# Optimization experiments

Hardware: AMD Instinct MI355X
Metric: run time of the kernel (lower is better)

Reference implementation:

```python
import math
import jax, jax.numpy as jnp
from jax import lax
import numpy as np

D_MODEL = 1024
BATCH = 4
SEQ = 4096
DEPTH = 1
DEC_BATCH = 4
DEC_SEQ = 8192

ATTN_GROUPS = ((128, 1), (512, 4), (2048, 16))
N_GROUPS = 3
ATTN_HEADS_PER_GROUP = 8
ATTN_HEAD_DIM = 64
ATTN_WIDTH = N_GROUPS * ATTN_HEADS_PER_GROUP * ATTN_HEAD_DIM
ATTN_OUT_WIDTH = ATTN_HEADS_PER_GROUP * ATTN_HEAD_DIM
HALF_TAPS = ATTN_GROUPS[0][0] // (2 * ATTN_GROUPS[0][1])
ATTN_BLOCK = HALF_TAPS
ALIBI_SLOPES = tuple(2.0 ** (-8.0 * (j + 1) / ATTN_HEADS_PER_GROUP) for j in range(ATTN_HEADS_PER_GROUP))

HGRN_EXPAND = 128
HGRN_HEADS = D_MODEL // HGRN_EXPAND
HGRN_KEY_DIM = HGRN_EXPAND
HGRN_VAL_DIM = D_MODEL // HGRN_HEADS
HGRN_KEY_WIDTH = HGRN_HEADS * HGRN_KEY_DIM
HGRN_WIDTH = HGRN_HEADS * HGRN_VAL_DIM
HGRN_CHUNK = 64

D_FF = 2816
RMS_EPS = 1e-6
NEG_INF = -1e30

IN_SIZES = (ATTN_WIDTH, ATTN_WIDTH, ATTN_WIDTH,
            HGRN_KEY_WIDTH, HGRN_KEY_WIDTH, HGRN_KEY_WIDTH,
            HGRN_WIDTH, HGRN_WIDTH, D_MODEL, D_MODEL)
IN_WIDTH = sum(IN_SIZES)
IN_SPLITS = tuple(int(v) for v in np.cumsum(IN_SIZES)[:-1])


def rms_norm(x, g):
    xf = x.astype(jnp.float32)
    y = xf * lax.rsqrt(jnp.mean(xf * xf, axis=-1, keepdims=True) + RMS_EPS)
    return (y * g.astype(jnp.float32)).astype(x.dtype)


def swiglu(x, w_gu, w_down):
    a, b = jnp.split(x @ w_gu, 2, axis=-1)
    return (jax.nn.silu(a) * b) @ w_down


def dilated_window_attn(q, k, v, dilation, slopes):
    B, S, H, E = q.shape
    f32 = jnp.float32
    L = S // dilation
    nb = -(-L // ATTN_BLOCK)
    Lp = nb * ATTN_BLOCK

    def to_sub(t):
        return t.reshape(B, L, dilation, H, E).transpose(0, 2, 1, 3, 4).astype(f32)

    qs = jnp.pad(to_sub(q), ((0, 0), (0, 0), (0, Lp - L), (0, 0), (0, 0)))
    pad_kv = ((0, 0), (0, 0), (ATTN_BLOCK, Lp - L + ATTN_BLOCK), (0, 0), (0, 0))
    ks = jnp.pad(to_sub(k), pad_kv)
    vs = jnp.pad(to_sub(v), pad_kv)

    def band(t):
        return jnp.concatenate(
            [t[:, :, j * ATTN_BLOCK: j * ATTN_BLOCK + Lp].reshape(B, dilation, nb, ATTN_BLOCK, H, E)
             for j in range(3)], axis=3)

    qb = qs.reshape(B, dilation, nb, ATTN_BLOCK, H, E)
    kb, vb = band(ks), band(vs)
    s = jnp.einsum('bdnqhe,bdnkhe->bdnhqk', qb, kb) * (1.0 / math.sqrt(E))

    qi = jnp.arange(ATTN_BLOCK)
    kj = jnp.arange(3 * ATTN_BLOCK) - ATTN_BLOCK
    rel = kj[None, :] - qi[:, None]
    key_pos = jnp.arange(nb)[:, None] * ATTN_BLOCK + kj[None, :]
    valid = (jnp.abs(rel) <= HALF_TAPS)[None] & ((key_pos >= 0) & (key_pos < L))[:, None, :]
    bias = -(slopes * dilation)[:, None, None] * jnp.abs(rel).astype(f32)[None]
    s = jnp.where(valid[:, None], s + bias[None], NEG_INF)

    m = jnp.max(s, axis=-1, keepdims=True)
    p = jnp.exp(s - m)
    den = jnp.sum(p, axis=-1, keepdims=True)
    o = jnp.einsum('bdnhqk,bdnkhe->bdnqhe', p / den, vb)
    lse = (m + jnp.log(den))[..., 0]

    o = o.reshape(B, dilation, Lp, H, E)[:, :, :L].transpose(0, 2, 1, 3, 4).reshape(B, S, H, E)
    lse = lse.transpose(0, 1, 2, 4, 3).reshape(B, dilation, Lp, H)[:, :, :L]
    lse = lse.transpose(0, 2, 1, 3).reshape(B, S, H)
    return o, lse


def dilated_mixture_attention(a_q, a_k, a_v):
    B, S, _ = a_q.shape
    shp = (B, S, N_GROUPS, ATTN_HEADS_PER_GROUP, ATTN_HEAD_DIM)
    q, k, v = a_q.reshape(shp), a_k.reshape(shp), a_v.reshape(shp)
    slopes = jnp.asarray(ALIBI_SLOPES, jnp.float32)
    outs, lses = [], []
    for g, (_, dil) in enumerate(ATTN_GROUPS):
        o, lse = dilated_window_attn(q[:, :, g], k[:, :, g], v[:, :, g], dil, slopes)
        outs.append(o)
        lses.append(lse)
    w = jax.nn.softmax(jnp.stack(lses, axis=0), axis=0)
    o = jnp.sum(w[..., None] * jnp.stack(outs, axis=0), axis=0)
    return o.reshape(B, S, ATTN_OUT_WIDTH).astype(a_q.dtype)


def hgrn2_chunk_scan(q, k, log_f, v):
    B, S, H, K = q.shape
    V = v.shape[-1]
    C = HGRN_CHUNK
    nc = S // C

    def chunks(t):
        return t.reshape(B, nc, C, H, t.shape[-1]).transpose(1, 0, 3, 2, 4)

    qc, kc, gc, vc = chunks(q), chunks(k), chunks(log_f), chunks(v)
    b = jnp.cumsum(gc, axis=3)
    b_last = b[:, :, :, -1:]
    q_t = qc * jnp.exp(b)
    k_t = kc * jnp.exp(-b)
    k_end = kc * jnp.exp(b_last - b)
    causal = jnp.tril(jnp.ones((C, C), dtype=bool))
    A = jnp.where(causal, jnp.einsum('nbhtk,nbhsk->nbhts', q_t, k_t), 0.0)
    o_intra = jnp.einsum('nbhts,nbhsv->nbhtv', A, vc)

    def step(state, inp):
        q_i, k_i, v_i, dec = inp
        o = jnp.einsum('bhtk,bhkv->bhtv', q_i, state)
        state = state * dec[:, :, 0, :, None] + jnp.einsum('bhsk,bhsv->bhkv', k_i, v_i)
        return state, o

    state0 = jnp.zeros((B, H, K, V), jnp.float32)
    _, o_inter = lax.scan(step, state0, (q_t, k_end, vc, jnp.exp(b_last)))
    o = o_intra + o_inter
    return o.transpose(1, 0, 3, 2, 4).reshape(B, S, H, V)


def hgrn2_bidirectional(hq, hf_f, hf_b, hi, hg, lb_f, lb_b, norm_g):
    B, S, _ = hq.shape
    f32 = jnp.float32
    kshape = (B, S, HGRN_HEADS, HGRN_KEY_DIM)
    q = jax.nn.silu(hq.astype(f32)).reshape(kshape)
    v = hi.astype(f32).reshape(B, S, HGRN_HEADS, HGRN_VAL_DIM)

    def gates(raw, lb):
        f = lb + (1.0 - lb) * jax.nn.sigmoid(raw.astype(f32))
        return (1.0 - f).reshape(kshape), jnp.log(f).reshape(kshape)

    k_f, lf_f = gates(hf_f, lb_f)
    k_b, lf_b = gates(hf_b, lb_b)
    rev = lambda t: jnp.flip(t, axis=1)
    o = hgrn2_chunk_scan(q, k_f, lf_f, v) + rev(hgrn2_chunk_scan(rev(q), rev(k_b), rev(lf_b), rev(v)))
    o = o * lax.rsqrt(jnp.mean(o * o, axis=-1, keepdims=True) + RMS_EPS)
    o = o.reshape(B, S, HGRN_WIDTH) * norm_g.astype(f32) * jax.nn.silu(hg.astype(f32))
    return o.astype(hq.dtype)


def encoder_layer(x, l, ffn1_norm, ffn1_w_gu, ffn1_w_down, mix_norm, w_in,
                  hgrn_lb_fwd, hgrn_lb_bwd, hgrn_norm, w_branch_a, w_branch_b, w_out,
                  ffn2_norm, ffn2_w_gu, ffn2_w_down):
    x = x + 0.5 * swiglu(rms_norm(x, ffn1_norm[l]), ffn1_w_gu[l], ffn1_w_down[l])
    h = rms_norm(x, mix_norm[l])
    proj = h @ w_in[l]
    a_q, a_k, a_v, h_q, h_ff, h_fb, h_i, h_g, g_a, g_b = jnp.split(proj, IN_SPLITS, axis=-1)
    ya = dilated_mixture_attention(a_q, a_k, a_v)
    lb_f = jnp.cumsum(jax.nn.softmax(hgrn_lb_fwd.astype(jnp.float32), axis=0), axis=0)[l]
    lb_b = jnp.cumsum(jax.nn.softmax(hgrn_lb_bwd.astype(jnp.float32), axis=0), axis=0)[l]
    yb = hgrn2_bidirectional(h_q, h_ff, h_fb, h_i, h_g, lb_f, lb_b, hgrn_norm[l])
    merged = jax.nn.sigmoid(g_a) * (ya @ w_branch_a[l]) + jax.nn.sigmoid(g_b) * (yb @ w_branch_b[l])
    x = x + merged @ w_out[l]
    x = x + 0.5 * swiglu(rms_norm(x, ffn2_norm[l]), ffn2_w_gu[l], ffn2_w_down[l])
    return x


def setup_inputs(seed: int = 0) -> dict:
    key = jax.random.key(seed)
    ks = jax.random.split(key, 20)
    f32 = jnp.float32
    nrm = lambda k, shape, fan_in: jax.random.normal(k, shape, f32) * (fan_in ** -0.5)
    gain = lambda k, shape: 1.0 + 0.01 * jax.random.normal(k, shape, f32)
    return {
        "x_prompt": jax.random.normal(ks[0], (BATCH, SEQ, D_MODEL), f32),
        "x_sample": jax.random.normal(ks[1], (DEC_BATCH, DEC_SEQ, D_MODEL), f32),
        "ffn1_norm": gain(ks[2], (DEPTH, D_MODEL)),
        "ffn1_w_gu": nrm(ks[3], (DEPTH, D_MODEL, 2 * D_FF), D_MODEL),
        "ffn1_w_down": nrm(ks[4], (DEPTH, D_FF, D_MODEL), D_FF),
        "mix_norm": gain(ks[5], (DEPTH, D_MODEL)),
        "w_in": nrm(ks[6], (DEPTH, D_MODEL, IN_WIDTH), D_MODEL),
        "hgrn_lb_fwd": 0.1 * jax.random.normal(ks[7], (DEPTH + 1, HGRN_KEY_WIDTH), f32),
        "hgrn_lb_bwd": 0.1 * jax.random.normal(ks[8], (DEPTH + 1, HGRN_KEY_WIDTH), f32),
        "hgrn_norm": gain(ks[9], (DEPTH, HGRN_WIDTH)),
        "w_branch_a": nrm(ks[10], (DEPTH, ATTN_OUT_WIDTH, D_MODEL), ATTN_OUT_WIDTH),
        "w_branch_b": nrm(ks[11], (DEPTH, HGRN_WIDTH, D_MODEL), HGRN_WIDTH),
        "w_out": nrm(ks[12], (DEPTH, D_MODEL, D_MODEL), D_MODEL),
        "ffn2_norm": gain(ks[13], (DEPTH, D_MODEL)),
        "ffn2_w_gu": nrm(ks[14], (DEPTH, D_MODEL, 2 * D_FF), D_MODEL),
        "ffn2_w_down": nrm(ks[15], (DEPTH, D_FF, D_MODEL), D_FF),
        "final_norm": gain(ks[16], (D_MODEL,)),
    }


def reference(x_prompt, x_sample, ffn1_norm, ffn1_w_gu, ffn1_w_down, mix_norm, w_in,
              hgrn_lb_fwd, hgrn_lb_bwd, hgrn_norm, w_branch_a, w_branch_b, w_out,
              ffn2_norm, ffn2_w_gu, ffn2_w_down, final_norm):
    def trunk(x):
        for l in range(DEPTH):
            x = encoder_layer(x, l, ffn1_norm, ffn1_w_gu, ffn1_w_down, mix_norm, w_in,
                              hgrn_lb_fwd, hgrn_lb_bwd, hgrn_norm, w_branch_a, w_branch_b, w_out,
                              ffn2_norm, ffn2_w_gu, ffn2_w_down)
        return rms_norm(x, final_norm)

    y_prompt = trunk(x_prompt)
    y_sample = trunk(x_sample)
    return (y_prompt, y_sample)
```

## Files before the change

### kernel.hip

```cpp
#include <hip/hip_runtime.h>
#include <hip/hip_cooperative_groups.h>
#include <cstdio>
#include <cstdint>
#include <cstring>
namespace cg = cooperative_groups;
__device__ __forceinline__ int opq_tid() { int t = threadIdx.x; asm volatile("" : "+v"(t)); return t; }
__device__ __forceinline__ int opq_bid() { int b = blockIdx.x; asm volatile("" : "+s"(b)); return b; }
namespace pg8 {
#define PG8_LAS __attribute__((address_space(3)))
typedef unsigned short bf16_t;
typedef short bf16x8 __attribute__((ext_vector_type(8)));
typedef float f32x4 __attribute__((ext_vector_type(4)));
typedef unsigned u32x4 __attribute__((ext_vector_type(4)));
constexpr int BM = 256, BK = 64, HALF = 128, HTB = HALF * BK * 2  , STAGE_BYTES = 8 * HTB, NXCD = 8, WGM = 8;

__host__ __device__ __forceinline__ int lds_byte(int r, int c) { const int st = (r >> 4) * 2 + (c >> 5), rr = r & 15, cc = c & 31, ob = rr * 64 + cc * 2; return st * 1024 + (ob ^ (((ob >> 9) & 1) << 5)); }
__host__ __device__ __forceinline__ void stage_rc(int b, int& R, int& C) { const int st = b / 1024, sb = b % 1024, swz = sb ^ (((sb >> 9) & 1) << 5); R = (st >> 1) * 16 + swz / 64; C = (st & 1) * 32 + (swz % 64) / 2; }
__host__ __device__ __forceinline__ int perm32(int rho) { const int n = rho >> 4, i = rho & 15; return 8 * (i >> 2) + 4 * n + (i & 3); }

struct Unit { int pm, pn; };
struct Gemm { const bf16_t* A; const bf16_t* Bt; int M, N, K; };

struct StaticOrder {
    int nM, nN, nwg, G, c;
// ... 116 lines not shown
DI unsigned pk2(float lo, float hi) { unsigned r; asm volatile("v_cvt_pk_bf16_f32 %0, %1, %2" : "=v"(r) : "v"(lo), "v"(hi)); return r; }
DI float bflo(unsigned u) { return __uint_as_float(u << 16); }
DI float bfhi(unsigned u) { return __uint_as_float(u & 0xffff0000u); }
DI float bf1(bf16_t b) { return __uint_as_float(((unsigned)b) << 16); }
DI float sigm(float x) { return __builtin_amdgcn_rcpf(1.0f + __expf(-x)); }
DI float wave_sum(float v) {
#pragma unroll
  for (int o = 1; o < 64; o <<= 1) v += __shfl_xor(v, o);
  return v;
}
DI float wave_max(float v) {
#pragma unroll
  for (int o = 1; o < 64; o <<= 1) v = fmaxf(v, __shfl_xor(v, o));
  return v;
}

DI float ss16(const float* p) { const f32x4 a = *(const f32x4*)p, b = *(const f32x4*)(p + 4), c = *(const f32x4*)(p + 8), d = *(const f32x4*)(p + 12);
  return ((a[0] + a[1]) + (a[2] + a[3])) + ((b[0] + b[1]) + (b[2] + b[3])) + ((c[0] + c[1]) + (c[2] + c[3])) + ((d[0] + d[1]) + (d[2] + d[3])); }
enum { M_SWIGLU = 0, M_BF16S = 1, M_RESID = 2, M_MUL = 3, M_FMA = 4 };

struct EpiP {
  int mode, sig, split_tiles, ldo;
  const float* ss; bf16_t* ob; size_t split_stride;
  float* of; const float* r0; const float* r1; float alpha; int pad; float* ss_out;
  const bf16_t* sg; const float* tmp;
};
struct Epi {
  static constexpr bool PERM = false, AFTER_DRAIN = false;
  const PG8_LAS EpiP* lp;
  __device__ __forceinline__ void operator()(const f32x4 (&acc)[2][2][4][2], const pg8::Unit& u, int wr, int wc, int fr, int fq) const {
    const int mode = lp->mode, sig = lp->sig, split_tiles = lp->split_tiles, ldo = lp->ldo;
    const float* ss = lp->ss; bf16_t* ob = lp->ob; const size_t split_stride = lp->split_stride;
    float* of = lp->of; const float* r0 = lp->r0; const float* r1 = lp->r1; const float alpha = lp->alpha; float* ss_out = lp->ss_out;
    const bf16_t* sg = lp->sg; const float* tmp = lp->tmp;
    const int rowb = u.pm * 256 + wr * 64 + fr;
    if (mode == M_SWIGLU) {
#pragma unroll
      for (int ai = 0; ai < 2; ++ai)
#pragma unroll
        for (int m = 0; m < 4; ++m) {
          const int row = rowb + ai * 128 + m * 16;
          const float rs = rsqrtf(ss16(ss + (size_t)row * 16) * (1.0f / 1024.0f) + EPS);
          float h[8];
#pragma unroll
          for (int n = 0; n < 2; ++n)
#pragma unroll
            for (int j = 0; j < 4; ++j) { const float a = acc[ai][0][m][n][j] * rs, b = acc[ai][1][m][n][j] * rs; h[n * 4 + j] = a * sigm(a) * b; }
          u32x4 w; w.x = pk2(h[0], h[1]); w.y = pk2(h[2], h[3]); w.z = pk2(h[4], h[5]); w.w = pk2(h[6], h[7]);
          *(u32x4*)(ob + (size_t)row * FF + u.pn * 128 + wc * 32 + fq * 8) = w;
        }
    } else if (mode == M_BF16S) {
      int pn = u.pn; bf16_t* base = ob;
      if (split_tiles) { const int t = pn / split_tiles; base += (size_t)t * split_stride; pn -= t * split_tiles; }
#pragma unroll
      for (int ai = 0; ai < 2; ++ai)
#pragma unroll
        for (int m = 0; m < 4; ++m) {
          const int row = rowb + ai * 128 + m * 16;
          const float rs = rsqrtf(ss16(ss + (size_t)row * 16) * (1.0f / 1024.0f) + EPS);
#pragma unroll
          for (int bj = 0; bj < 2; ++bj) {
            float v[8];
#pragma unroll
            for (int n = 0; n < 2; ++n)
#pragma unroll
              for (int j = 0; j < 4; ++j) { float x = acc[ai][bj][m][n][j] * rs; if (sig) x = sigm(x); v[n * 4 + j] = x; }
            u32x4 w; w.x = pk2(v[0], v[1]); w.y = pk2(v[2], v[3]); w.z = pk2(v[4], v[5]); w.w = pk2(v[6], v[7]);
            *(u32x4*)(base + (size_t)row * ldo + pn * 256 + bj * 128 + wc * 32 + fq * 8) = w;
          }
        }
    } else if (mode == M_RESID) {
#pragma unroll
      for (int ai = 0; ai < 2; ++ai)
#pragma unroll
        for (int m = 0; m < 4; ++m) {
          const int row = rowb + ai * 128 + m * 16;
          const float* rp = row < TP ? r0 + (size_t)row * D : r1 + (size_t)(row - TP) * D;
          float s2 = 0.f;
#pragma unroll
          for (int bj = 0; bj < 2; ++bj)
#pragma unroll
            for (int n = 0; n < 2; ++n) {
              const int c0 = u.pn * 256 + bj * 128 + wc * 32 + n * 16 + fq * 4;
              const f32x4 r = *(const f32x4*)(rp + c0);
              const f32x4 o = r + alpha * acc[ai][bj][m][n];
              *(f32x4*)(of + (size_t)row * D + c0) = o;
              if (ob) { u32x2 w; w.x = pk2(o[0], o[1]); w.y = pk2(o[2], o[3]); *(u32x2*)(ob + (size_t)row * D + c0) = w; }
              s2 += (o[0] * o[0] + o[1] * o[1]) + (o[2] * o[2] + o[3] * o[3]);
            }
// ... 9 lines not shown
#pragma unroll
          for (int bj = 0; bj < 2; ++bj)
#pragma unroll
            for (int n = 0; n < 2; ++n) {
              const int c0 = u.pn * 256 + bj * 128 + wc * 32 + n * 16 + fq * 4;
              const u32x2 g2 = *(const u32x2*)(sg + (size_t)row * D + c0);
              f32x4 gv; gv[0] = bflo(g2.x); gv[1] = bfhi(g2.x); gv[2] = bflo(g2.y); gv[3] = bfhi(g2.y);
              if (mode == M_MUL) {
                *(f32x4*)(of + (size_t)row * D + c0) = gv * acc[ai][bj][m][n];
              } else {
                const f32x4 t4 = *(const f32x4*)(tmp + (size_t)row * D + c0);
                const f32x4 o = t4 + gv * acc[ai][bj][m][n];
                u32x2 w; w.x = pk2(o[0], o[1]); w.y = pk2(o[2], o[3]); *(u32x2*)(ob + (size_t)row * D + c0) = w;
              }
            }
        }
    }
  }
};

constexpr size_t SZ_WGU = (size_t)2 * FF * D * 2, SZ_WD = (size_t)D * FF * 2, SZ_WIN = (size_t)NIN * D * 2;
constexpr size_t OFF_WGU1 = 0, OFF_WD1 = OFF_WGU1 + SZ_WGU, OFF_WGU2 = OFF_WD1 + SZ_WD, OFF_WD2 = OFF_WGU2 + SZ_WGU, OFF_WIN = OFF_WD2 + SZ_WD;
constexpr size_t OFF_WA = OFF_WIN + SZ_WIN, OFF_WB = OFF_WA + (size_t)D * 512 * 2, OFF_WO = OFF_WB + (size_t)D * D * 2, OFF_XB = OFF_WO + (size_t)D * D * 2;
constexpr size_t OFF_SS = OFF_XB + (size_t)T * D * 2, OFF_CTR = OFF_SS + (size_t)4 * T * 16 * 4, OFF_BIG = OFF_CTR + 256;
constexpr size_t B_ACT = 0, B_PROJH = 0, B_OFB = (size_t)T * 4096 * 2, B_HG = 0, B_YB = (size_t)T * D * 2, B_QKV = B_YB + (size_t)T * D * 2;
constexpr size_t B_OG = B_QKV + (size_t)THALF * 4608 * 2, B_LSE = B_OG + (size_t)3 * T * 512 * 2, B_YA = 0, B_SGA = B_QKV, B_SGB = B_SGA + (size_t)T * D * 2, B_TMP = B_SGB + (size_t)T * D * 2;
constexpr size_t WS_NEED = OFF_BIG + B_TMP + (size_t)T * D * 4;

struct PhaseDesc { int type, M, N, K; const bf16_t* A; const bf16_t* Bt; EpiP e; };
struct Params {
  const float* in[17];
  float* out; unsigned char* ws;
  PhaseDesc ph[18];
};

enum { MAP_NAT = 0, MAP_P32 = 1, MAP_GU = 2 };
DI int srccol(int map, int np) {
  if (map == MAP_NAT) return np;
  if (map == MAP_P32) return (np & ~31) + pg8::perm32(np & 31);
  const int pn = np >> 8, w = np & 255, bj = w >> 7, wc = (w & 127) >> 5, n = (w & 31) >> 4, fq = (w & 15) >> 2, j = w & 3;
  return bj * FF + 128 * pn + 32 * wc + 8 * fq + 4 * n + j;
}
DI void transpose_item(const float* W, int K, int Nsrc, const float* gain, bf16_t* WT, int map, float* scr, int item, int nblk, int lane) {
  const int kb = item / nblk, nb = item % nblk, k0 = 64 * kb, n0 = 32 * nb;
  const int sc = srccol(map, n0 + (lane & 31));
#pragma unroll 8
  for (int i = 0; i < 32; ++i) { const int kk = 2 * i + (lane >> 5); scr[kk * 33 + (lane & 31)] = W[(size_t)(k0 + kk) * Nsrc + sc]; }
  asm volatile("s_waitcnt lgkmcnt(0)" ::: "memory");
  const int c = lane & 7;
  float g8[8];
#pragma unroll
  for (int e = 0; e < 8; ++e) g8[e] = gain ? gain[k0 + 8 * c + e] : 1.0f;
#pragma unroll
  for (int j = 0; j < 4; ++j) {
    const int n = (lane >> 3) + 8 * j; const float* s = scr + (8 * c) * 33 + n;
    u32x4 o; o.x = pk2(s[0 * 33] * g8[0], s[1 * 33] * g8[1]); o.y = pk2(s[2 * 33] * g8[2], s[3 * 33] * g8[3]);
    o.z = pk2(s[4 * 33] * g8[4], s[5 * 33] * g8[5]); o.w = pk2(s[6 * 33] * g8[6], s[7 * 33] * g8[7]);
    *(u32x4*)(WT + (size_t)(n0 + n) * K + k0 + 8 * c) = o;
  }
  asm volatile("s_waitcnt lgkmcnt(0)" ::: "memory");
}

DI void prep_phase(const Params& p, unsigned char* shm) {
  const int tid = opq_tid(), wid = tid >> 6, lane = tid & 63;
  const int bid = opq_bid(); const int gw = bid * 8 + wid, NGW = gridDim.x * 8;
  unsigned char* ws = p.ws;
  if (bid == 0 && tid < 64) ((unsigned*)(ws + OFF_CTR))[tid] = 0u;
  { float* ss0 = (float*)(ws + OFF_SS); bf16_t* xb = (bf16_t*)(ws + OFF_XB);
    for (int row = gw; row < T; row += NGW) {
      const float* xr = row < TP ? p.in[0] + (size_t)row * D : p.in[1] + (size_t)(row - TP) * D;
      f32x4 v[4]; float s = 0.f;
#pragma unroll
      for (int j = 0; j < 4; ++j) { v[j] = *(const f32x4*)(xr + 4 * lane + 256 * j); s += (v[j][0] * v[j][0] + v[j][1] * v[j][1]) + (v[j][2] * v[j][2] + v[j][3] * v[j][3]); }
      s = wave_sum(s);
      if (lane < 16) ss0[(size_t)row * 16 + lane] = lane == 0 ? s : 0.f;
#pragma unroll
      for (int j = 0; j < 4; ++j) { u32x2 w; w.x = pk2(v[j][0], v[j][1]); w.y = pk2(v[j][2], v[j][3]); *(u32x2*)(xb + (size_t)row * D + 4 * lane + 256 * j) = w; }
    } }
  float* scr = (float*)(shm + wid * 8704);
  for (int wsel = 0; wsel < 8; ++wsel) {
    const float* W; const float* gain = nullptr; bf16_t* WT; int K, Nsrc, Nd, map;
    switch (wsel) {
      case 0: W = p.in[3]; gain = p.in[2]; WT = (bf16_t*)(ws + OFF_WGU1); K = D; Nsrc = 2 * FF; Nd = 2 * FF; map = MAP_GU; break;
      case 1: W = p.in[4]; WT = (bf16_t*)(ws + OFF_WD1); K = FF; Nsrc = D; Nd = D; map = MAP_NAT; break;
      case 2: W = p.in[6]; gain = p.in[5]; WT = (bf16_t*)(ws + OFF_WIN); K = D; Nsrc = NIN; Nd = NIN; map = MAP_P32; break;
      case 3: W = p.in[10]; WT = (bf16_t*)(ws + OFF_WA); K = 512; Nsrc = D; Nd = D; map = MAP_NAT; break;
      case 4: W = p.in[11]; WT = (bf16_t*)(ws + OFF_WB); K = D; Nsrc = D; Nd = D; map = MAP_NAT; break;
      case 5: W = p.in[12]; WT = (bf16_t*)(ws + OFF_WO); K = D; Nsrc = D; Nd = D; map = MAP_NAT; break;
      case 6: W = p.in[14]; gain = p.in[13]; WT = (bf16_t*)(ws + OFF_WGU2); K = D; Nsrc = 2 * FF; Nd = 2 * FF; map = MAP_GU; break;
      default: W = p.in[15]; WT = (bf16_t*)(ws + OFF_WD2); K = FF; Nsrc = D; Nd = D; map = MAP_NAT; break;
// ... 141 lines not shown
          if (pb != 0.f) { const int pos = t + d * (tl + 64 * r - 64); o += pb * bf1(vb[(size_t)(s0 + pos) * 4608]); }
        }
      }
    }
    ya[(size_t)row * 512 + j * 64 + lane] = (bf16_t)(pk2(o / l, 0.f) & 0xffffu);
  }
}


typedef float f32x16 __attribute__((ext_vector_type(16)));
typedef short s16x4 __attribute__((ext_vector_type(4)));
typedef __bf16 bf16v2_t __attribute__((ext_vector_type(2)));
typedef float f32v2_t __attribute__((ext_vector_type(2)));
DI unsigned pk2c(float a, float b) { f32v2_t v = {a, b}; bf16v2_t r = __builtin_convertvector(v, bf16v2_t); return __builtin_bit_cast(unsigned, r); }
#define MFMA32(a, b, c) __builtin_amdgcn_mfma_f32_32x32x16_bf16((a), (b), (c), 0, 0, 0)
DI int crow(int i, int h) { return (i & 3) + 8 * (i >> 2) + 4 * h; }
DI void tr_read4(unsigned a0, unsigned a1, unsigned a2, unsigned a3, s16x4& r0, s16x4& r1, s16x4& r2, s16x4& r3) {
  asm volatile("ds_read_b64_tr_b16 %0, %4\n\tds_read_b64_tr_b16 %1, %5\n\tds_read_b64_tr_b16 %2, %6\n\tds_read_b64_tr_b16 %3, %7\n\ts_waitcnt lgkmcnt(0)"
               : "=&v"(r0), "=&v"(r1), "=&v"(r2), "=&v"(r3) : "v"(a0), "v"(a1), "v"(a2), "v"(a3) : "memory");
}
constexpr int AROW = 144;
constexpr int AV_OFF = 384 * AROW;

DI void attn_phase(const Params& p, int half, unsigned char* shm) {
  const int tid = opq_tid(), wid = tid >> 6, lane = tid & 63, bid = opq_bid();
  const int q32 = lane & 31, h = lane >> 5;
  const bf16_t* qkv = (const bf16_t*)(p.ws + OFF_BIG + B_QKV);
  bf16_t* og = (bf16_t*)(p.ws + OFF_BIG + B_OG);
  float* ml = (float*)(p.ws + OFF_BIG + B_LSE);
  const unsigned lbase = (unsigned)(size_t)(PG8_LAS unsigned char*)shm;
  for (int unit = bid; unit < 2304; unit += (int)gridDim.x) {
    const int g = unit / 768, rem = unit % 768, j = rem & 7, cidx = rem >> 3;
    const int d = g == 0 ? 1 : (g == 1 ? 4 : 16);
    int seq_row0, S, w;
    if (half == 0) { if (cidx < 64) { seq_row0 = (cidx >> 4) * 4096; S = 4096; w = cidx & 15; } else { seq_row0 = TP; S = 8192; w = cidx - 64; } }
    else { seq_row0 = TP + (1 + (cidx >> 5)) * 8192; S = 8192; w = cidx & 31; }
    const int r = w % d, c = w / d, L = S / d;
    const int lrow0 = seq_row0 - half * THALF;
    const int ki0 = 256 * c - 64;
    const size_t colq = (size_t)g * 512 + j * 64;
    __syncthreads();
#pragma unroll
    for (int it = 0; it < 6; ++it) {
      const int idx = tid + 512 * it, slot = idx >> 3, ch = idx & 7, ki = ki0 + slot;
      u32x4 kv = {0u, 0u, 0u, 0u}, vv = {0u, 0u, 0u, 0u};
      if (ki >= 0 && ki < L) { const bf16_t* rp = qkv + (size_t)(lrow0 + r + d * ki) * 4608 + colq + ch * 8; kv = *(const u32x4*)(rp + 1536); vv = *(const u32x4*)(rp + 3072); }
      *(u32x4*)(shm + slot * AROW + ch * 16) = kv; *(u32x4*)(shm + AV_OFF + slot * AROW + ch * 16) = vv;
    }
    pg8::bf16x8 qf[4];
    { const bf16_t* qp = qkv + (size_t)(lrow0 + r + d * (256 * c + 32 * wid + q32)) * 4608 + colq + 8 * h;
#pragma unroll
      for (int ks = 0; ks < 4; ++ks) qf[ks] = *(const pg8::bf16x8*)(qp + 16 * ks); }
    __syncthreads();
    f32x16 st[5];
#pragma unroll
    for (int kt = 0; kt < 5; ++kt) {
#pragma unroll
      for (int i = 0; i < 16; ++i) st[kt][i] = 0.f;
#pragma unroll
      for (int ks = 0; ks < 4; ++ks) {
        const pg8::bf16x8 kf = *(const pg8::bf16x8*)(shm + (32 * wid + 32 * kt + q32) * AROW + (16 * ks + 8 * h) * 2);
        st[kt] = MFMA32(kf, qf[ks], st[kt]);
      }
    }
    const float slope_d = exp2f(-(float)(j + 1)) * (float)d;
    int hu = h, qu = q32; asm volatile("" : "+v"(hu), "+v"(qu));
    float m = -1e30f;
#pragma unroll
    for (int kt = 0; kt < 5; ++kt)
#pragma unroll
      for (int i = 0; i < 16; ++i) {
        const int rel = 32 * kt + crow(i, hu) - qu - 64; const int ki = ki0 + 32 * wid + 32 * kt + crow(i, hu);
        const int arel = rel < 0 ? -rel : rel;
        const bool valid = arel <= 64 && ki >= 0 && ki < L;
        const float s = valid ? st[kt][i] * 0.125f - slope_d * (float)arel : -1e30f;
        st[kt][i] = s; m = fmaxf(m, s);
// ... 15 lines not shown
#pragma unroll
    for (int kt = 0; kt < 5; ++kt)
#pragma unroll
      for (int s2 = 0; s2 < 2; ++s2) {
        u32x4 pw; pw.x = pk2c(st[kt][8 * s2 + 0], st[kt][8 * s2 + 1]); pw.y = pk2c(st[kt][8 * s2 + 2], st[kt][8 * s2 + 3]);
        pw.z = pk2c(st[kt][8 * s2 + 4], st[kt][8 * s2 + 5]); pw.w = pk2c(st[kt][8 * s2 + 6], st[kt][8 * s2 + 7]);
        const pg8::bf16x8 pa = __builtin_bit_cast(pg8::bf16x8, pw);
        const unsigned a = vaddr0 + (32 * kt + 16 * s2) * AROW;
        s16x4 lo0, hi0, lo1, hi1;
        tr_read4(a, a + 8 * AROW, a + 64, a + 8 * AROW + 64, lo0, hi0, lo1, hi1);
        const pg8::bf16x8 v0 = __builtin_shufflevector(lo0, hi0, 0, 1, 2, 3, 4, 5, 6, 7), v1 = __builtin_shufflevector(lo1, hi1, 0, 1, 2, 3, 4, 5, 6, 7);
        o[0] = MFMA32(pa, v0, o[0]); o[1] = MFMA32(pa, v1, o[1]);
      }
    const int rowq0 = half * THALF + lrow0 + r + d * (256 * c + 32 * wid);
#pragma unroll
    for (int et = 0; et < 2; ++et)
#pragma unroll
      for (int i = 0; i < 16; ++i) {
        const int row = rowq0 + d * crow(i, h);
        og[((size_t)g * T + row) * 512 + j * 64 + 32 * et + q32] = (bf16_t)(pk2c(o[et][i], 0.f) & 0xffffu);
      }
    if (h == 0) { const int row = rowq0 + d * q32; f32v2_t v = {m, l}; *(f32v2_t*)(ml + (((size_t)g * T + row) * 8 + j) * 2) = v; }
  }
}


DI void tr_read2(unsigned a0, unsigned a1, s16x4& r0, s16x4& r1) {
  asm volatile("ds_read_b64_tr_b16 %0, %2\n\tds_read_b64_tr_b16 %1, %3\n\ts_waitcnt lgkmcnt(0)" : "=&v"(r0), "=&v"(r1) : "v"(a0), "v"(a1) : "memory");
}
constexpr int HP = 272;
constexpr int H_QT = 0, H_KT = 64 * HP, H_KE = 2 * 64 * HP, H_VV = 3 * 64 * HP, H_ST = H_VV + 64 * AROW, H_DEC = H_ST + 64 * HP, H_GG = H_DEC + 512;
DI void hgrn_phase(const Params& p, unsigned char* shm) {
  const int chain = opq_bid();
  if (chain >= 256) return;
  const int tid = opq_tid(), wid = tid >> 6, lane = tid & 63;
  const int vh = chain & 1, dir = (chain >> 1) & 1, head = (chain >> 2) & 7, seq = chain >> 5;
  const int slen = seq < 4 ? 4096 : 8192, row0 = seq < 4 ? seq * 4096 : TP + (seq - 4) * 8192, nchunks = slen >> 6;
  const bf16_t* pj = (const bf16_t*)(p.ws + OFF_BIG + B_PROJH);
  bf16_t* od = (bf16_t*)(p.ws + OFF_BIG + B_OFB) + (size_t)dir * T * D;
  const float* lbw = dir ? p.in[8] : p.in[7];
  const unsigned lbase = (unsigned)(size_t)(PG8_LAS unsigned char*)shm;
  const int c2 = 2 * lane;
  const float lb0 = 1.0f / (1.0f + __expf(lbw[D + head * 128 + c2] - lbw[head * 128 + c2]));
  const float lb1 = 1.0f / (1.0f + __expf(lbw[D + head * 128 + c2 + 1] - lbw[head * 128 + c2 + 1]));
  for (int i = tid; i < 64 * HP / 4; i += 512) ((unsigned*)(shm + H_ST))[i] = 0u;
  f32x16 Sacc[2];
#pragma unroll
  for (int b = 0; b < 2; ++b)
#pragma unroll
    for (int i = 0; i < 16; ++i) Sacc[b][i] = 0.f;
  unsigned rq[8], rf[8]; u32x4 rv;
#define HG_LOAD(cc) do { _Pragma("unroll") for (int ii = 0; ii < 8; ++ii) { const int il = 64 * (cc) + 8 * wid + ii; const int t = dir ? slen - 1 - il : il; \
      const bf16_t* bp = pj + (size_t)(row0 + t) * 4096 + head * 128 + c2; rq[ii] = *(const unsigned*)bp; rf[ii] = *(const unsigned*)(bp + 1024 * (1 + dir)); } \
    { const int il = 64 * (cc) + (tid >> 3); const int t = dir ? slen - 1 - il : il; rv = *(const u32x4*)(pj + (size_t)(row0 + t) * 4096 + 3072 + head * 128 + vh * 64 + (tid & 7) * 8); } } while (0)
  HG_LOAD(0);
  for (int c = 0; c < nchunks; ++c) {
    int hu = lane >> 5, qu = lane & 31; asm volatile("" : "+v"(hu), "+v"(qu));
    float q0[8], q1[8], k0[8], k1[8], P0[8], P1[8];
    float run0 = 1.f, run1 = 1.f;
#pragma unroll
    for (int ii = 0; ii < 8; ++ii) {
      const float hq0 = bflo(rq[ii]), hq1 = bfhi(rq[ii]), hf0 = bflo(rf[ii]), hf1 = bfhi(rf[ii]);
      const float s0 = sigm(hf0), s1 = sigm(hf1);
      run0 *= lb0 + (1.0f - lb0) * s0; run1 *= lb1 + (1.0f - lb1) * s1;
      P0[ii] = run0; P1[ii] = run1;
      k0[ii] = (1.0f - lb0) * (1.0f - s0); k1[ii] = (1.0f - lb1) * (1.0f - s1);
      q0[ii] = hq0 * sigm(hq0); q1[ii] = hq1 * sigm(hq1);
    }
    { f32v2_t gg = {run0, run1}; *(f32v2_t*)(shm + H_GG + (wid * 128 + c2) * 4) = gg; }
    *(u32x4*)(shm + H_VV + (tid >> 3) * AROW + (tid & 7) * 16) = rv;
    __syncthreads();
    float pre0 = 1.f, pre1 = 1.f, dec0 = 1.f, dec1 = 1.f;
#pragma unroll
    for (int w2 = 0; w2 < 8; ++w2) { const f32v2_t gg = *(const f32v2_t*)(shm + H_GG + (w2 * 128 + c2) * 4); dec0 *= gg[0]; dec1 *= gg[1]; if (w2 < wid) { pre0 *= gg[0]; pre1 *= gg[1]; } }
#pragma unroll
    for (int ii = 0; ii < 8; ++ii) {
      const float Pa = pre0 * P0[ii], Pb = pre1 * P1[ii];
      const float ia = __builtin_amdgcn_rcpf(Pa), ib = __builtin_amdgcn_rcpf(Pb);
      const float kta = k0[ii] * ia, ktb = k1[ii] * ib;
      const int off = (8 * wid + ii) * HP + c2 * 2;
      *(unsigned*)(shm + H_QT + off) = pk2c(q0[ii] * Pa, q1[ii] * Pb);
      *(unsigned*)(shm + H_KT + off) = pk2c(kta, ktb);
      *(unsigned*)(shm + H_KE + off) = pk2c(kta * dec0, ktb * dec1);
    }
    if (wid == 0) { f32v2_t dd = {dec0, dec1}; *(f32v2_t*)(shm + H_DEC + c2 * 4) = dd; }
    __syncthreads();
    if (c + 1 < nchunks) HG_LOAD(c + 1);
    const int i16 = lane & 15, q4 = i16 >> 2, p4 = i16 & 3, blk = (lane >> 4) & 1;
    if (wid < 4) {
      const int tb = wid >> 1, vb = wid & 1;
// ... 87 lines not shown
      for (int e = 0; e < 4; ++e) { acc[2 * e] += wg * bflo(a[e]); acc[2 * e + 1] += wg * bfhi(a[e]); }
    }
    const float inv = __builtin_amdgcn_rcpf(den);
    u32x4 w; w.x = pk2c(acc[0] * inv, acc[1] * inv); w.y = pk2c(acc[2] * inv, acc[3] * inv); w.z = pk2c(acc[4] * inv, acc[5] * inv); w.w = pk2c(acc[6] * inv, acc[7] * inv);
    *(u32x4*)(ya + (size_t)row * 512 + c0) = w;
  }
}

DI void final_phase(const Params& p) {
  const int tid = opq_tid(), wid = tid >> 6, lane = tid & 63;
  const int bid = opq_bid(); const int gw = bid * 8 + wid, NGW = gridDim.x * 8;
  const float* ss3 = (const float*)(p.ws + OFF_SS) + (size_t)3 * T * 16; const float* g = p.in[16];
  f32x4 g4[4];
#pragma unroll
  for (int j = 0; j < 4; ++j) g4[j] = *(const f32x4*)(g + 4 * lane + 256 * j);
  for (int row = gw; row < T; row += NGW) {
    const float rs = rsqrtf(ss16(ss3 + (size_t)row * 16) * (1.0f / 1024.0f) + EPS);
    float* xr = p.out + (size_t)row * D;
#pragma unroll
    for (int j = 0; j < 4; ++j) { f32x4 v = *(const f32x4*)(xr + 4 * lane + 256 * j); v = v * rs * g4[j]; *(f32x4*)(xr + 4 * lane + 256 * j) = v; }
  }
}

enum { PT_GEMM = 0, PT_HGRN = 1, PT_COMBINE = 2, PT_ATTN0 = 3, PT_ATTN1 = 4, PT_FINAL = 5, PT_MERGE = 6 };
constexpr int NPH = 18;
__global__ void __launch_bounds__(512, 2) fwd_megakernel(Params p) {
  extern __shared__ __attribute__((aligned(16))) unsigned char shm[];
  cg::grid_group grid = cg::this_grid();
  prep_phase(p, shm);
  grid.sync();
  for (int ph = 0; ph < NPH; ++ph) {
    const int type = p.ph[ph].type;
    if (type == PT_GEMM) {
      __syncthreads();
      if (threadIdx.x == 0) *(EpiP*)(shm + 131072) = p.ph[ph].e;
      __syncthreads();
      pg8::Gemm g; g.A = p.ph[ph].A; g.Bt = p.ph[ph].Bt; g.M = p.ph[ph].M; g.N = p.ph[ph].N; g.K = p.ph[ph].K;
      Epi E; E.lp = (const PG8_LAS EpiP*)((PG8_LAS unsigned char*)shm + 131072);
      pg8::StaticOrder S; S.init(g.M, g.N, (int)gridDim.x, opq_bid());
      int nrep = 1;
#if defined(REP_PH)
      if (ph == REP_PH) nrep = 2;
#endif
      for (int rr = 0; rr < nrep; ++rr) {
        if (rr) grid.sync();
        pg8::gemm_phase<Epi, pg8::StaticOrder>((PG8_LAS unsigned char*)shm, g, S, E);
      }
    } else if (type == PT_HGRN) { hgrn_phase(p, shm);
#if defined(REP_HGRN)
      grid.sync(); hgrn_phase(p, shm);
#endif
    }
    else if (type == PT_COMBINE) combine_phase(p);
    else if (type == PT_ATTN0) { attn_phase(p, 0, shm);
#if defined(REP_ATTN)
      grid.sync(); attn_phase(p, 0, shm);
#endif
    }
    else if (type == PT_ATTN1) { attn_phase(p, 1, shm);
#if defined(REP_ATTN)
      grid.sync(); attn_phase(p, 1, shm);
#endif
    }
    else if (type == PT_MERGE) merge_phase(p);
    else final_phase(p);
    if (ph < NPH - 1) grid.sync();
  }
}

static void fill_phases(Params& p) {
  unsigned char* ws = p.ws; unsigned char* big = ws + OFF_BIG;
  float* ssb = (float*)(ws + OFF_SS); bf16_t* xb = (bf16_t*)(ws + OFF_XB);
  float* ss0 = ssb; float* ss1 = ssb + (size_t)T * 16; float* ss2 = ssb + (size_t)2 * T * 16; float* ss3 = ssb + (size_t)3 * T * 16;
  const bf16_t* win = (const bf16_t*)(ws + OFF_WIN);
  auto gemm = [&](int i, const bf16_t* A, const bf16_t* Bt, int M, int N, int K) -> EpiP& {
    PhaseDesc& d = p.ph[i]; d.type = PT_GEMM; d.M = M; d.N = N; d.K = K; d.A = A; d.Bt = Bt; d.e.mode = M_BF16S; d.e.ldo = D; d.e.alpha = 1.0f; return d.e; };
  auto other = [&](int i, int type) { p.ph[i].type = type; };
  { EpiP& e = gemm(0, xb, (const bf16_t*)(ws + OFF_WGU1), T, 2 * FF, D); e.mode = M_SWIGLU; e.ss = ss0; e.ob = (bf16_t*)(big + B_ACT); }
  { EpiP& e = gemm(1, (const bf16_t*)(big + B_ACT), (const bf16_t*)(ws + OFF_WD1), T, D, FF); e.mode = M_RESID; e.alpha = 0.5f; e.of = p.out; e.r0 = p.in[0]; e.r1 = p.in[1]; e.ob = xb; e.ss_out = ss1; }
  { EpiP& e = gemm(2, xb, win + (size_t)4608 * D, T, 4096, D); e.ss = ss1; e.ob = (bf16_t*)(big + B_PROJH); e.ldo = 4096; }
  other(3, PT_HGRN);
  { EpiP& e = gemm(4, xb, win + (size_t)8704 * D, T, 1024, D); e.ss = ss1; e.ob = (bf16_t*)(big + B_HG); e.ldo = 1024; }
  other(5, PT_COMBINE);
  for (int half = 0; half < 2; ++half) {
    EpiP& e = gemm(6 + 2 * half, xb + (size_t)half * THALF * D, win, THALF, 4608, D); e.ss = ss1 + (size_t)half * THALF * 16; e.ob = (bf16_t*)(big + B_QKV); e.ldo = 4608;
    other(7 + 2 * half, half ? PT_ATTN1 : PT_ATTN0);
  }
  other(10, PT_MERGE);
  { EpiP& e = gemm(11, xb, win + (size_t)9728 * D, T, 2048, D); e.ss = ss1; e.sig = 1; e.ob = (bf16_t*)(big + B_SGA); e.ldo = 1024; e.split_tiles = 4; e.split_stride = (size_t)T * D; }
  { EpiP& e = gemm(12, (const bf16_t*)(big + B_YA), (const bf16_t*)(ws + OFF_WA), T, D, 512); e.mode = M_MUL; e.sg = (const bf16_t*)(big + B_SGA); e.of = (float*)(big + B_TMP); }
  { EpiP& e = gemm(13, (const bf16_t*)(big + B_YB), (const bf16_t*)(ws + OFF_WB), T, D, D); e.mode = M_FMA; e.sg = (const bf16_t*)(big + B_SGB); e.tmp = (const float*)(big + B_TMP); e.ob = (bf16_t*)(big + B_SGB); }
  { EpiP& e = gemm(14, (const bf16_t*)(big + B_SGB), (const bf16_t*)(ws + OFF_WO), T, D, D); e.mode = M_RESID; e.alpha = 1.0f; e.of = p.out; e.r0 = p.out; e.r1 = p.out + (size_t)TP * D; e.ob = xb; e.ss_out = ss2; }
  { EpiP& e = gemm(15, xb, (const bf16_t*)(ws + OFF_WGU2), T, 2 * FF, D); e.mode = M_SWIGLU; e.ss = ss2; e.ob = (bf16_t*)(big + B_ACT); }
  { EpiP& e = gemm(16, (const bf16_t*)(big + B_ACT), (const bf16_t*)(ws + OFF_WD2), T, D, FF); e.mode = M_RESID; e.alpha = 0.5f; e.of = p.out; e.r0 = p.out; e.r1 = p.out + (size_t)TP * D; e.ob = nullptr; e.ss_out = ss3; }
  other(17, PT_FINAL);
}

extern "C" void kernel_launch(void* const* d_in, const int* in_sizes, int n_in, void* d_out, int out_size, void* d_ws, size_t ws_size, hipStream_t stream) {
  constexpr int kDynLds = 131072 + 256;
  static int grid_blocks = 0;
  if (!grid_blocks) {
    if (n_in != 17 || out_size != T * D || ws_size < WS_NEED) { fprintf(stderr, "kernel_launch: unexpected shapes (n_in %d out %d ws %zu need %zu)\n", n_in, out_size, ws_size, (size_t)WS_NEED); grid_blocks = -1; return; }
    int dev = 0, cus = 0, per_cu = 0;
    (void)hipGetDevice(&dev);
    (void)hipDeviceGetAttribute(&cus, hipDeviceAttributeMultiprocessorCount, dev);
    (void)hipFuncSetAttribute((const void*)fwd_megakernel, hipFuncAttributeMaxDynamicSharedMemorySize, kDynLds);
    (void)hipOccupancyMaxActiveBlocksPerMultiprocessor(&per_cu, (const void*)fwd_megakernel, 512, kDynLds);
    if (per_cu < 1) per_cu = 1;
    grid_blocks = cus * per_cu;
  }
  if (grid_blocks < 0) return;
  static Params p;
  memset(&p, 0, sizeof(p));
  for (int i = 0; i < 17; ++i) p.in[i] = (const float*)d_in[i];
  p.out = (float*)d_out; p.ws = (unsigned char*)d_ws;
  fill_phases(p);
  void* args[] = {&p};
  hipError_t e = hipLaunchCooperativeKernel((const void*)fwd_megakernel, dim3(grid_blocks), dim3(512), args, kDynLds, stream);
  if (e != hipSuccess) fprintf(stderr, "cooperative launch failed: %s (grid %d)\n", hipGetErrorString(e), grid_blocks);
}
```

Before: 5.418 ms.

## Replace grid syncs with XCD-hierarchical barrier, prefetch attention K/V, XCD-aware tile order

Swaps cooperative grid.sync between phases for a two-level barrier: blocks first meet per XCD, then one representative per XCD joins a top-level counter. Blocks also get a virtual id ordered by XCD so GEMM tiles are assigned per chiplet. The attention phase prefetches the next unit's K/V into registers while the current unit computes. The SiLU on the HGRN query moves into the projection GEMM epilogue. This adds barrier state that is cleared with a memset before each launch, raises register pressure in attention, and uses a spin-timeout fallback.

```diff
diff --git a/kernel.hip b/kernel.hip
--- a/kernel.hip
+++ b/kernel.hip
@@ -162,14 +162,14 @@
 struct EpiP {
   int mode, sig, split_tiles, ldo;
   const float* ss; bf16_t* ob; size_t split_stride;
-  float* of; const float* r0; const float* r1; float alpha; int pad; float* ss_out;
+  float* of; const float* r0; const float* r1; float alpha; int silu_tiles; float* ss_out;
   const bf16_t* sg; const float* tmp;
 };
 struct Epi {
   static constexpr bool PERM = false, AFTER_DRAIN = false;
   const PG8_LAS EpiP* lp;
   __device__ __forceinline__ void operator()(const f32x4 (&acc)[2][2][4][2], const pg8::Unit& u, int wr, int wc, int fr, int fq) const {
-    const int mode = lp->mode, sig = lp->sig, split_tiles = lp->split_tiles, ldo = lp->ldo;
+    const int mode = lp->mode, sig = lp->sig, split_tiles = lp->split_tiles, ldo = lp->ldo, silu_tiles = lp->silu_tiles;
     const float* ss = lp->ss; bf16_t* ob = lp->ob; const size_t split_stride = lp->split_stride;
     float* of = lp->of; const float* r0 = lp->r0; const float* r1 = lp->r1; const float alpha = lp->alpha; float* ss_out = lp->ss_out;
     const bf16_t* sg = lp->sg; const float* tmp = lp->tmp;
@@ -204,7 +204,7 @@
 #pragma unroll
             for (int n = 0; n < 2; ++n)
 #pragma unroll
-              for (int j = 0; j < 4; ++j) { float x = acc[ai][bj][m][n][j] * rs; if (sig) x = sigm(x); v[n * 4 + j] = x; }
+              for (int j = 0; j < 4; ++j) { float x = acc[ai][bj][m][n][j] * rs; if (sig) x = sigm(x); else if (u.pn < silu_tiles) x = x * sigm(x); v[n * 4 + j] = x; }
             u32x4 w; w.x = pk2(v[0], v[1]); w.y = pk2(v[2], v[3]); w.z = pk2(v[4], v[5]); w.w = pk2(v[6], v[7]);
             *(u32x4*)(base + (size_t)row * ldo + pn * 256 + bj * 128 + wc * 32 + fq * 8) = w;
           }
@@ -260,7 +260,7 @@
 constexpr size_t SZ_WGU = (size_t)2 * FF * D * 2, SZ_WD = (size_t)D * FF * 2, SZ_WIN = (size_t)NIN * D * 2;
 constexpr size_t OFF_WGU1 = 0, OFF_WD1 = OFF_WGU1 + SZ_WGU, OFF_WGU2 = OFF_WD1 + SZ_WD, OFF_WD2 = OFF_WGU2 + SZ_WGU, OFF_WIN = OFF_WD2 + SZ_WD;
 constexpr size_t OFF_WA = OFF_WIN + SZ_WIN, OFF_WB = OFF_WA + (size_t)D * 512 * 2, OFF_WO = OFF_WB + (size_t)D * D * 2, OFF_XB = OFF_WO + (size_t)D * D * 2;
-constexpr size_t OFF_SS = OFF_XB + (size_t)T * D * 2, OFF_CTR = OFF_SS + (size_t)4 * T * 16 * 4, OFF_BIG = OFF_CTR + 256;
+constexpr size_t OFF_SS = OFF_XB + (size_t)T * D * 2, OFF_CTR = OFF_SS + (size_t)4 * T * 16 * 4, OFF_BAR = OFF_CTR + 256, OFF_BIG = OFF_BAR + (size_t)3456 * 4;
 constexpr size_t B_ACT = 0, B_PROJH = 0, B_OFB = (size_t)T * 4096 * 2, B_HG = 0, B_YB = (size_t)T * D * 2, B_QKV = B_YB + (size_t)T * D * 2;
 constexpr size_t B_OG = B_QKV + (size_t)THALF * 4608 * 2, B_LSE = B_OG + (size_t)3 * T * 512 * 2, B_YA = 0, B_SGA = B_QKV, B_SGB = B_SGA + (size_t)T * D * 2, B_TMP = B_SGB + (size_t)T * D * 2;
 constexpr size_t WS_NEED = OFF_BIG + B_TMP + (size_t)T * D * 4;
@@ -303,7 +303,6 @@
   const int tid = opq_tid(), wid = tid >> 6, lane = tid & 63;
   const int bid = opq_bid(); const int gw = bid * 8 + wid, NGW = gridDim.x * 8;
   unsigned char* ws = p.ws;
-  if (bid == 0 && tid < 64) ((unsigned*)(ws + OFF_CTR))[tid] = 0u;
   { float* ss0 = (float*)(ws + OFF_SS); bf16_t* xb = (bf16_t*)(ws + OFF_XB);
     for (int row = gw; row < T; row += NGW) {
       const float* xr = row < TP ? p.in[0] + (size_t)row * D : p.in[1] + (size_t)(row - TP) * D;
@@ -491,6 +490,16 @@
 constexpr int AROW = 144;
 constexpr int AV_OFF = 384 * AROW;
 
+struct AUnit { int g, j, d, r, c, L, lrow0, ki0; size_t colq; };
+DI AUnit attn_decode(int unit, int half) {
+  AUnit a; a.g = unit / 768; const int rem = unit % 768; a.j = rem & 7; const int cidx = rem >> 3;
+  a.d = a.g == 0 ? 1 : (a.g == 1 ? 4 : 16);
+  int seq_row0, S, w;
+  if (half == 0) { if (cidx < 64) { seq_row0 = (cidx >> 4) * 4096; S = 4096; w = cidx & 15; } else { seq_row0 = TP; S = 8192; w = cidx - 64; } }
+  else { seq_row0 = TP + (1 + (cidx >> 5)) * 8192; S = 8192; w = cidx & 31; }
+  a.r = w % a.d; a.c = w / a.d; a.L = S / a.d; a.lrow0 = seq_row0 - half * THALF; a.ki0 = 256 * a.c - 64; a.colq = (size_t)a.g * 512 + a.j * 64;
+  return a;
+}
 DI void attn_phase(const Params& p, int half, unsigned char* shm) {
   const int tid = opq_tid(), wid = tid >> 6, lane = tid & 63, bid = opq_bid();
   const int q32 = lane & 31, h = lane >> 5;
@@ -498,29 +507,29 @@
   bf16_t* og = (bf16_t*)(p.ws + OFF_BIG + B_OG);
   float* ml = (float*)(p.ws + OFF_BIG + B_LSE);
   const unsigned lbase = (unsigned)(size_t)(PG8_LAS unsigned char*)shm;
+  u32x4 kreg[6], vreg[6];
+#define AT_FETCH(UU) do { const AUnit f = attn_decode((UU), half); \
+    _Pragma("unroll") for (int it = 0; it < 6; ++it) { const int idx = tid + 512 * it, slot = idx >> 3, ch = idx & 7, ki = f.ki0 + slot; \
+      u32x4 kv = {0u, 0u, 0u, 0u}, vv = {0u, 0u, 0u, 0u}; \
+      if (ki >= 0 && ki < f.L) { const bf16_t* rp = qkv + (size_t)(f.lrow0 + f.r + f.d * ki) * 4608 + f.colq + ch * 8; kv = *(const u32x4*)(rp + 1536); vv = *(const u32x4*)(rp + 3072); } \
+      kreg[it] = kv; vreg[it] = vv; } \
+    } while (0)
+  if (bid < 2304) AT_FETCH(bid);
   for (int unit = bid; unit < 2304; unit += (int)gridDim.x) {
-    const int g = unit / 768, rem = unit % 768, j = rem & 7, cidx = rem >> 3;
-    const int d = g == 0 ? 1 : (g == 1 ? 4 : 16);
-    int seq_row0, S, w;
-    if (half == 0) { if (cidx < 64) { seq_row0 = (cidx >> 4) * 4096; S = 4096; w = cidx & 15; } else { seq_row0 = TP; S = 8192; w = cidx - 64; } }
-    else { seq_row0 = TP + (1 + (cidx >> 5)) * 8192; S = 8192; w = cidx & 31; }
-    const int r = w % d, c = w / d, L = S / d;
-    const int lrow0 = seq_row0 - half * THALF;
-    const int ki0 = 256 * c - 64;
-    const size_t colq = (size_t)g * 512 + j * 64;
-    __syncthreads();
-#pragma unroll
-    for (int it = 0; it < 6; ++it) {
-      const int idx = tid + 512 * it, slot = idx >> 3, ch = idx & 7, ki = ki0 + slot;
-      u32x4 kv = {0u, 0u, 0u, 0u}, vv = {0u, 0u, 0u, 0u};
-      if (ki >= 0 && ki < L) { const bf16_t* rp = qkv + (size_t)(lrow0 + r + d * ki) * 4608 + colq + ch * 8; kv = *(const u32x4*)(rp + 1536); vv = *(const u32x4*)(rp + 3072); }
-      *(u32x4*)(shm + slot * AROW + ch * 16) = kv; *(u32x4*)(shm + AV_OFF + slot * AROW + ch * 16) = vv;
-    }
+    const AUnit a = attn_decode(unit, half);
+    const int g = a.g, j = a.j, d = a.d, r = a.r, c = a.c, L = a.L, lrow0 = a.lrow0, ki0 = a.ki0;
     pg8::bf16x8 qf[4];
-    { const bf16_t* qp = qkv + (size_t)(lrow0 + r + d * (256 * c + 32 * wid + q32)) * 4608 + colq + 8 * h;
+    { const bf16_t* qp = qkv + (size_t)(lrow0 + r + d * (256 * c + 32 * wid + q32)) * 4608 + a.colq + 8 * h;
 #pragma unroll
       for (int ks = 0; ks < 4; ++ks) qf[ks] = *(const pg8::bf16x8*)(qp + 16 * ks); }
     __syncthreads();
+#pragma unroll
+    for (int it = 0; it < 6; ++it) {
+      const int idx = tid + 512 * it, slot = idx >> 3, ch = idx & 7;
+      *(u32x4*)(shm + slot * AROW + ch * 16) = kreg[it]; *(u32x4*)(shm + AV_OFF + slot * AROW + ch * 16) = vreg[it];
+    }
+    __syncthreads();
+    if (unit + (int)gridDim.x < 2304) AT_FETCH(unit + (int)gridDim.x);
     f32x16 st[5];
 #pragma unroll
     for (int kt = 0; kt < 5; ++kt) {
@@ -582,6 +591,7 @@
       }
     if (h == 0) { const int row = rowq0 + d * q32; f32v2_t v = {m, l}; *(f32v2_t*)(ml + (((size_t)g * T + row) * 8 + j) * 2) = v; }
   }
+#undef AT_FETCH
 }
 
 
@@ -625,7 +635,7 @@
       run0 *= lb0 + (1.0f - lb0) * s0; run1 *= lb1 + (1.0f - lb1) * s1;
       P0[ii] = run0; P1[ii] = run1;
       k0[ii] = (1.0f - lb0) * (1.0f - s0); k1[ii] = (1.0f - lb1) * (1.0f - s1);
-      q0[ii] = hq0 * sigm(hq0); q1[ii] = hq1 * sigm(hq1);
+      q0[ii] = hq0; q1[ii] = hq1;
     }
     { f32v2_t gg = {run0, run1}; *(f32v2_t*)(shm + H_GG + (wid * 128 + c2) * 4) = gg; }
     *(u32x4*)(shm + H_VV + (tid >> 3) * AROW + (tid & 7) * 16) = rv;
@@ -759,13 +769,96 @@
   }
 }
 
+#define XB_TMO      128
+#define XB_XCNT(j)  (256  + 64 * (j))
+#define XB_XSUB(j)  (1280 + 64 * (j))
+#define XB_XGEN(j)  (2304 + 64 * (j))
+#define XB_TOP      3328
+#define XB_TOPGEN   3392
+#define XCD_BAR_WORDS 3456
+#define XB_SPIN_CAP (1u << 18)
+#define XLAS __attribute__((address_space(3)))
+
+__device__ __forceinline__ unsigned xb_ld(unsigned* p)              { return __hip_atomic_load(p, __ATOMIC_RELAXED, __HIP_MEMORY_SCOPE_AGENT); }
+__device__ __forceinline__ unsigned xb_add(unsigned* p, unsigned v) { return __hip_atomic_fetch_add(p, v, __ATOMIC_RELAXED, __HIP_MEMORY_SCOPE_AGENT); }
+__device__ __forceinline__ unsigned xb_xcc_id() { return (unsigned)__builtin_amdgcn_s_getreg((3 << 11) | 20) & 0xFu; }
+#define XB_SPIN(cond, bar) do { unsigned _sp = 0; while (cond) { __builtin_amdgcn_s_sleep(1); \
+    if ((++_sp & 255u) == 0u) { if (xb_ld(&(bar)[XB_TMO])) break; if (_sp > XB_SPIN_CAP) { atomicAdd(&(bar)[XB_TMO], 1u); break; } } } } while (0)
+
+struct XcdBarrier {
+    unsigned* bar; unsigned x;
+    volatile XLAS unsigned* st;
+};
+
+__device__ __forceinline__ XcdBarrier xcd_barrier_post(unsigned* bar, volatile XLAS unsigned* st) {
+    XcdBarrier b; b.bar = bar; b.x = xb_xcc_id(); b.st = st;
+    if (threadIdx.x == 0) (void)xb_add(&bar[XB_XCNT(b.x)], 1u);
+    return b;
+}
+__device__ __forceinline__ void xcd_barrier_complete(unsigned* bar, unsigned x, unsigned& nloc, unsigned& nx) {
+    const unsigned G = gridDim.x * gridDim.y * gridDim.z;
+    unsigned sum, cnt, mine, sp = 0u;
+    for (;;) {
+        sum = 0u; cnt = 0u; mine = 0u;
+#pragma unroll
+        for (unsigned j = 0; j < 16; ++j) { const unsigned c = xb_ld(&bar[XB_XCNT(j)]); sum += c; cnt += (c > 0u) ? 1u : 0u; mine = (j == x) ? c : mine; }
+        if (sum == G) break;
+        __builtin_amdgcn_s_sleep(1);
+        if ((++sp & 255u) == 0u) { if (xb_ld(&bar[XB_TMO])) break; if (sp > XB_SPIN_CAP) { atomicAdd(&bar[XB_TMO], 1u); break; } }
+    }
+    nloc = mine > 0u ? mine : 1u; nx = cnt > 0u ? cnt : 1u;
+}
+
+__device__ __forceinline__ void xcd_barrier(const XcdBarrier& b) {
+    asm volatile("s_waitcnt vmcnt(0)" ::: "memory");
+    __syncthreads();
+    if (threadIdx.x == 0) {
+        unsigned* bar = b.bar;
+        __builtin_amdgcn_s_waitcnt(0);
+        unsigned nloc = b.st[0], nx = b.st[1];
+        if (nloc == 0u) { xcd_barrier_complete(bar, b.x, nloc, nx); b.st[0] = nloc; b.st[1] = nx; }
+        const unsigned old = xb_add(&bar[XB_XSUB(b.x)], 1u);
+        const unsigned gen = old / nloc;
+        if (old + 1u == (gen + 1u) * nloc) {
+            __builtin_amdgcn_fence(__ATOMIC_RELEASE, "agent");
+            asm volatile("s_waitcnt vmcnt(0)" ::: "memory");
+            const unsigned og = xb_add(&bar[XB_TOP], 1u);
+            const unsigned tg = og / nx;
+            if (og + 1u == (tg + 1u) * nx) xb_add(&bar[XB_TOPGEN], 1u);
+            else XB_SPIN(xb_ld(&bar[XB_TOPGEN]) == tg, bar);
+            __builtin_amdgcn_fence(__ATOMIC_ACQUIRE, "agent");
+            xb_add(&bar[XB_XGEN(b.x)], 1u);
+            asm volatile("s_waitcnt vmcnt(0)" ::: "memory");
+        } else {
+            XB_SPIN(xb_ld(&bar[XB_XGEN(b.x)]) == gen, bar);
+            __builtin_amdgcn_fence(__ATOMIC_ACQUIRE, "agent");
+            asm volatile("s_waitcnt vmcnt(0)" ::: "memory");
+        }
+    }
+    __syncthreads();
+}
+
+
 enum { PT_GEMM = 0, PT_HGRN = 1, PT_COMBINE = 2, PT_ATTN0 = 3, PT_ATTN1 = 4, PT_FINAL = 5, PT_MERGE = 6 };
 constexpr int NPH = 18;
 __global__ void __launch_bounds__(512, 2) fwd_megakernel(Params p) {
   extern __shared__ __attribute__((aligned(16))) unsigned char shm[];
   cg::grid_group grid = cg::this_grid();
+  unsigned* ctr = (unsigned*)(p.ws + OFF_CTR);
+  if (threadIdx.x == 0) { *(volatile unsigned*)(shm + 131072 + 200) = 0u; *(volatile unsigned*)(shm + 131072 + 204) = 0u; }
+  __syncthreads();
+  const XcdBarrier xb = xcd_barrier_post((unsigned*)(p.ws + OFF_BAR), (volatile XLAS unsigned*)((XLAS unsigned char*)shm + 131072 + 200));
+  unsigned my_x = 0, my_rank = 0;
+  if (threadIdx.x == 0) { my_x = (unsigned)__builtin_amdgcn_s_getreg((3 << 11) | 20) & 0xFu; if (my_x > 7u) my_x = 7u; my_rank = __hip_atomic_fetch_add(ctr + my_x, 1u, __ATOMIC_RELAXED, __HIP_MEMORY_SCOPE_AGENT); }
   prep_phase(p, shm);
   grid.sync();
+  if (threadIdx.x == 0) {
+    bool ok = true;
+    for (int x = 0; x < 8; ++x) ok = ok && (__hip_atomic_load(ctr + x, __ATOMIC_RELAXED, __HIP_MEMORY_SCOPE_AGENT) * 8u == gridDim.x);
+    *(int*)(shm + 131072 + 192) = ok ? (int)(my_rank * 8u + my_x) : (int)blockIdx.x;
+  }
+  __syncthreads();
+  const int vcu = __builtin_amdgcn_readfirstlane(*(const int*)(shm + 131072 + 192));
   for (int ph = 0; ph < NPH; ++ph) {
     const int type = p.ph[ph].type;
     if (type == PT_GEMM) {
@@ -774,7 +867,7 @@
       __syncthreads();
       pg8::Gemm g; g.A = p.ph[ph].A; g.Bt = p.ph[ph].Bt; g.M = p.ph[ph].M; g.N = p.ph[ph].N; g.K = p.ph[ph].K;
       Epi E; E.lp = (const PG8_LAS EpiP*)((PG8_LAS unsigned char*)shm + 131072);
-      pg8::StaticOrder S; S.init(g.M, g.N, (int)gridDim.x, opq_bid());
+      int vc = vcu; asm volatile("" : "+s"(vc)); pg8::StaticOrder S; S.init(g.M, g.N, (int)gridDim.x, vc);
       int nrep = 1;
 #if defined(REP_PH)
       if (ph == REP_PH) nrep = 2;
@@ -801,7 +894,7 @@
     }
     else if (type == PT_MERGE) merge_phase(p);
     else final_phase(p);
-    if (ph < NPH - 1) grid.sync();
+    if (ph < NPH - 1) xcd_barrier(xb);
   }
 }
 
@@ -815,7 +908,7 @@
   auto other = [&](int i, int type) { p.ph[i].type = type; };
   { EpiP& e = gemm(0, xb, (const bf16_t*)(ws + OFF_WGU1), T, 2 * FF, D); e.mode = M_SWIGLU; e.ss = ss0; e.ob = (bf16_t*)(big + B_ACT); }
   { EpiP& e = gemm(1, (const bf16_t*)(big + B_ACT), (const bf16_t*)(ws + OFF_WD1), T, D, FF); e.mode = M_RESID; e.alpha = 0.5f; e.of = p.out; e.r0 = p.in[0]; e.r1 = p.in[1]; e.ob = xb; e.ss_out = ss1; }
-  { EpiP& e = gemm(2, xb, win + (size_t)4608 * D, T, 4096, D); e.ss = ss1; e.ob = (bf16_t*)(big + B_PROJH); e.ldo = 4096; }
+  { EpiP& e = gemm(2, xb, win + (size_t)4608 * D, T, 4096, D); e.ss = ss1; e.ob = (bf16_t*)(big + B_PROJH); e.ldo = 4096; e.silu_tiles = 4; }
   other(3, PT_HGRN);
   { EpiP& e = gemm(4, xb, win + (size_t)8704 * D, T, 1024, D); e.ss = ss1; e.ob = (bf16_t*)(big + B_HG); e.ldo = 1024; }
   other(5, PT_COMBINE);
@@ -852,6 +945,7 @@
   for (int i = 0; i < 17; ++i) p.in[i] = (const float*)d_in[i];
   p.out = (float*)d_out; p.ws = (unsigned char*)d_ws;
   fill_phases(p);
+  (void)hipMemsetAsync((unsigned char*)d_ws + OFF_CTR, 0, 256 + 3456 * 4, stream);
   void* args[] = {&p};
   hipError_t e = hipLaunchCooperativeKernel((const void*)fwd_megakernel, dim3(grid_blocks), dim3(512), args, kDynLds, stream);
   if (e != hipSuccess) fprintf(stderr, "cooperative launch failed: %s (grid %d)\n", hipGetErrorString(e), grid_blocks);
```

New measurement: 5.260 ms. 2.9% less time.
